# Optimization experiments

Measured on AMD Instinct MI355X. Metric: run time of the kernel, lower is better.

## Reference

```python
"""Hybrid streaming encoder trunk (YOCO-style dual path), one inference step for two request groups.

Layers 0..N_A-1 (mixer A): macaron half-step SwiGLU -> multi-scale causal pooling mixer -> macaron half-step SwiGLU.
Layers N_A..DEPTH-1 (mixer B): macaron half-step SwiGLU -> multi-head latent attention reading ONE shared
compressed latent / decoupled rotary key computed from the stream after the last A layer -> macaron half-step SwiGLU.
All token mixing is chunk-causal with CHUNK = 64.

Inputs:
  x_prompt    (BATCH, SEQ, D_MODEL)         first SEQ frames of BATCH new streams (positions 0..SEQ-1)
  x_sample    (DEC_BATCH, DEC_SEQ, D_MODEL) next frames of DEC_BATCH running streams (positions PAST_LEN..)
  state_pool  (N_A, DEC_BATCH, POOL_STATE, D_MODEL) last 15 normed pooling-mixer input rows per A layer
  cache_ckv   (DEC_BATCH, PAST_LEN, KV_LORA)   shared MLA compressed latent rows of the cached frames
  cache_krope (DEC_BATCH, PAST_LEN, QK_ROPE)   shared MLA decoupled rotary key rows (normed, rotated)
  followed by the weights.
Output tuple:
  (y_prompt (BATCH, SEQ, D_MODEL),
   y_sample (DEC_BATCH, DEC_SEQ, D_MODEL),
   new_pool_prompt (N_A, BATCH, POOL_STATE, D_MODEL),
   new_pool_sample (N_A, DEC_BATCH, POOL_STATE, D_MODEL),
   new_ckv_prompt (BATCH, SEQ, KV_LORA),
   new_krope_prompt (BATCH, SEQ, QK_ROPE),
   new_ckv_sample (DEC_BATCH, DEC_SEQ, KV_LORA),
   new_krope_sample (DEC_BATCH, DEC_SEQ, QK_ROPE))
"""
import jax, jax.numpy as jnp
from jax import lax

D_MODEL = 1024
BATCH = 32
SEQ = 2048
DEPTH = 4
DEC_BATCH = 8
DEC_SEQ = 32
PAST_LEN = 1024

CHUNK = 64
N_A = DEPTH // 2
N_B = DEPTH - N_A
POOL_WINDOWS = (2, 4, 8, 16)
N_POOL_GROUPS = len(POOL_WINDOWS)
POOL_GROUP = D_MODEL // N_POOL_GROUPS
POOL_STATE = max(POOL_WINDOWS) - 1
N_HEADS = D_MODEL // 128
QK_NOPE = 128
QK_ROPE = 64
V_HEAD = 128
KV_LORA = D_MODEL // 4
Q_LORA = 3 * D_MODEL // 8
D_FF = ((8 * D_MODEL // 3 + 127) // 128) * 128
ROPE_BASE = 10000.0
Q_BLOCK = 128
EPS = 1e-6
ATTN_SCALE = (QK_NOPE + QK_ROPE) ** -0.5


def rms_norm(x, g):
    xf = x.astype(jnp.float32)
    y = xf * lax.rsqrt(jnp.mean(xf * xf, axis=-1, keepdims=True) + EPS)
    return (y * g.astype(jnp.float32)).astype(x.dtype)


def swiglu(h, w_in, w_out):
    gate, up = jnp.split(h @ w_in, 2, axis=-1)
    return (jax.nn.silu(gate) * up) @ w_out


def rope(x, pos):
    half = x.shape[-1] // 2
    inv = ROPE_BASE ** (-(jnp.arange(0, x.shape[-1], 2, dtype=jnp.float32) / x.shape[-1]))
    ang = pos.astype(jnp.float32)[:, None] * inv[None, :]
    cos = jnp.cos(ang)[None, :, None, :]
    sin = jnp.sin(ang)[None, :, None, :]
    xf = x.astype(jnp.float32)
    x1, x2 = xf[..., :half], xf[..., half:]
    return jnp.concatenate([x1 * cos - x2 * sin, x2 * cos + x1 * sin], axis=-1).astype(x.dtype)


def pool_mix(h, prev, start, w_pool, scale):
    B, S, _ = h.shape
    ext = jnp.concatenate([prev.astype(h.dtype), h], axis=1)
    pos_ext = start - POOL_STATE + jnp.arange(POOL_STATE + S)
    extf = jnp.where((pos_ext >= 0)[None, :, None], ext.astype(jnp.float32), 0.0)
    cs = jnp.concatenate([jnp.zeros((B, 1, D_MODEL), jnp.float32), jnp.cumsum(extf, axis=1)], axis=1)
    pos = start + jnp.arange(S)
    end = cs[:, POOL_STATE + 1:]
    hf = h.astype(jnp.float32)
    diffs = []
    for g, w in enumerate(POOL_WINDOWS):
        lo, hi = g * POOL_GROUP, (g + 1) * POOL_GROUP
        begin = cs[:, POOL_STATE + 1 - w:POOL_STATE + 1 - w + S, lo:hi]
        cnt = jnp.minimum(pos + 1, w).astype(jnp.float32)[None, :, None]
        diffs.append((end[..., lo:hi] - begin) / cnt - hf[..., lo:hi])
    d = jnp.stack(diffs, axis=2).astype(h.dtype)
    out = jnp.einsum('bsgc,gcd->bsgd', d, w_pool).reshape(B, S, D_MODEL)
    return out * scale, ext[:, -POOL_STATE:]


def mla_shared_latent(x, pos, kv_norm, w_dkv, c_norm, w_kr, kr_norm):
    h = rms_norm(x, kv_norm)
    c = rms_norm(h @ w_dkv, c_norm)
    kr = rope(rms_norm(h @ w_kr, kr_norm)[:, :, None, :], pos)[:, :, 0]
    return c, kr


def mla_shared_kv(c_all, w_uk, kn_norm, w_uv):
    B, T, _ = c_all.shape
    k_nope = rms_norm((c_all @ w_uk).reshape(B, T, N_HEADS, QK_NOPE), kn_norm)
    v = (c_all @ w_uv).reshape(B, T, N_HEADS, V_HEAD)
    return k_nope, v


def mla_attend(h, pos, start, P, k_nope, k_rope, v, w_dq, q_lat_norm, w_uq, qn_norm, qr_norm, w_o):
    B, S, _ = h.shape
    q_lat = rms_norm(h @ w_dq, q_lat_norm)
    q = (q_lat @ w_uq).reshape(B, S, N_HEADS, QK_NOPE + QK_ROPE)
    q_nope = rms_norm(q[..., :QK_NOPE], qn_norm)
    q_rope = rope(rms_norm(q[..., QK_NOPE:], qr_norm), pos)
    outs = []
    for qb in range(-(-S // Q_BLOCK)):
        q0 = qb * Q_BLOCK
        q1 = min(S, q0 + Q_BLOCK)
        nk = P + q1
        s = (jnp.einsum('bqhd,bkhd->bhqk', q_nope[:, q0:q1], k_nope[:, :nk], preferred_element_type=jnp.float32)
             + jnp.einsum('bqhr,bkr->bhqk', q_rope[:, q0:q1], k_rope[:, :nk], preferred_element_type=jnp.float32)) * ATTN_SCALE
        qc = (start + jnp.arange(q0, q1)) // CHUNK
        kc = (start - P + jnp.arange(nk)) // CHUNK
        s = jnp.where((kc[None, :] <= qc[:, None])[None, None], s, -jnp.inf)
        p = jax.nn.softmax(s, axis=-1)
        outs.append(jnp.einsum('bhqk,bkhd->bqhd', p.astype(v.dtype), v[:, :nk]))
    o = jnp.concatenate(outs, axis=1).reshape(B, S, N_HEADS * V_HEAD)
    return o @ w_o


def trunk(x, pool_prev, ckv_past, kr_past, start,
          ffn1_norm, ffn1_w_in, ffn1_w_out, mix_norm, ffn2_norm, ffn2_w_in, ffn2_w_out,
          pool_w, pool_scale, kv_norm, w_dkv, c_norm, w_kr, kr_norm, w_uk, kn_norm, w_uv,
          w_dq, q_lat_norm, w_uq, qn_norm, qr_norm, w_o):
    B, S, _ = x.shape
    P = ckv_past.shape[1]
    pos = start + jnp.arange(S, dtype=jnp.int32)
    new_pool = []
    c_new = kr_new = k_nope = k_rope = v = None
    for layer in range(DEPTH):
        if layer == N_A:
            c_new, kr_new = mla_shared_latent(x, pos, kv_norm, w_dkv, c_norm, w_kr, kr_norm)
            c_all = jnp.concatenate([ckv_past.astype(c_new.dtype), c_new], axis=1)
            k_rope = jnp.concatenate([kr_past.astype(kr_new.dtype), kr_new], axis=1)
            k_nope, v = mla_shared_kv(c_all, w_uk, kn_norm, w_uv)
        x = x + 0.5 * swiglu(rms_norm(x, ffn1_norm[layer]), ffn1_w_in[layer], ffn1_w_out[layer])
        h = rms_norm(x, mix_norm[layer])
        if layer < N_A:
            m, st = pool_mix(h, pool_prev[layer], start, pool_w[layer], pool_scale[layer])
            new_pool.append(st)
        else:
            i = layer - N_A
            m = mla_attend(h, pos, start, P, k_nope, k_rope, v, w_dq[i], q_lat_norm[i], w_uq[i],
                           qn_norm[i], qr_norm[i], w_o[i])
        x = x + m
        x = x + 0.5 * swiglu(rms_norm(x, ffn2_norm[layer]), ffn2_w_in[layer], ffn2_w_out[layer])
    return x, jnp.stack(new_pool, axis=0), c_new, kr_new


def setup_inputs(seed: int = 0) -> dict:
    key = jax.random.key(seed)
    ks = jax.random.split(key, 40)
    f32 = jnp.float32
    nrm = lambda k, shape, s: jax.random.normal(k, shape, f32) * s
    gain = lambda k, shape: 1.0 + 0.01 * jax.random.normal(k, shape, f32)
    HQ = N_HEADS * (QK_NOPE + QK_ROPE)
    return {
        'x_prompt': nrm(ks[0], (BATCH, SEQ, D_MODEL), 1.0),
        'x_sample': nrm(ks[1], (DEC_BATCH, DEC_SEQ, D_MODEL), 1.0),
        'state_pool': nrm(ks[2], (N_A, DEC_BATCH, POOL_STATE, D_MODEL), 1.0),
        'cache_ckv': nrm(ks[3], (DEC_BATCH, PAST_LEN, KV_LORA), 1.0),
        'cache_krope': nrm(ks[4], (DEC_BATCH, PAST_LEN, QK_ROPE), 1.0),
        'ffn1_norm': gain(ks[5], (DEPTH, D_MODEL)),
        'ffn1_w_in': nrm(ks[6], (DEPTH, D_MODEL, 2 * D_FF), D_MODEL ** -0.5),
        'ffn1_w_out': nrm(ks[7], (DEPTH, D_FF, D_MODEL), D_FF ** -0.5),
        'mix_norm': gain(ks[8], (DEPTH, D_MODEL)),
        'ffn2_norm': gain(ks[9], (DEPTH, D_MODEL)),
        'ffn2_w_in': nrm(ks[10], (DEPTH, D_MODEL, 2 * D_FF), D_MODEL ** -0.5),
        'ffn2_w_out': nrm(ks[11], (DEPTH, D_FF, D_MODEL), D_FF ** -0.5),
        'pool_w': nrm(ks[12], (N_A, N_POOL_GROUPS, POOL_GROUP, POOL_GROUP), POOL_GROUP ** -0.5),
        'pool_scale': 0.5 + 0.05 * jax.random.normal(ks[13], (N_A, D_MODEL), f32),
        'kv_norm': gain(ks[14], (D_MODEL,)),
        'w_dkv': nrm(ks[15], (D_MODEL, KV_LORA), D_MODEL ** -0.5),
        'c_norm': gain(ks[16], (KV_LORA,)),
        'w_kr': nrm(ks[17], (D_MODEL, QK_ROPE), D_MODEL ** -0.5),
        'kr_norm': gain(ks[18], (QK_ROPE,)),
        'w_uk': nrm(ks[19], (KV_LORA, N_HEADS * QK_NOPE), KV_LORA ** -0.5),
        'kn_norm': gain(ks[20], (QK_NOPE,)),
        'w_uv': nrm(ks[21], (KV_LORA, N_HEADS * V_HEAD), KV_LORA ** -0.5),
        'w_dq': nrm(ks[22], (N_B, D_MODEL, Q_LORA), D_MODEL ** -0.5),
        'q_lat_norm': gain(ks[23], (N_B, Q_LORA)),
        'w_uq': nrm(ks[24], (N_B, Q_LORA, HQ), Q_LORA ** -0.5),
        'qn_norm': gain(ks[25], (N_B, QK_NOPE)),
        'qr_norm': gain(ks[26], (N_B, QK_ROPE)),
        'w_o': nrm(ks[27], (N_B, N_HEADS * V_HEAD, D_MODEL), (N_HEADS * V_HEAD) ** -0.5),
    }


def reference(x_prompt, x_sample, state_pool, cache_ckv, cache_krope,
              ffn1_norm, ffn1_w_in, ffn1_w_out, mix_norm, ffn2_norm, ffn2_w_in, ffn2_w_out,
              pool_w, pool_scale, kv_norm, w_dkv, c_norm, w_kr, kr_norm, w_uk, kn_norm, w_uv,
              w_dq, q_lat_norm, w_uq, qn_norm, qr_norm, w_o):
    Bp = x_prompt.shape[0]
    pool_prev_p = jnp.zeros((N_A, Bp, POOL_STATE, D_MODEL), x_prompt.dtype)
    ckv_prev_p = jnp.zeros((Bp, 0, KV_LORA), x_prompt.dtype)
    kr_prev_p = jnp.zeros((Bp, 0, QK_ROPE), x_prompt.dtype)
    y_prompt, new_pool_prompt, new_ckv_prompt, new_krope_prompt = trunk(
        x_prompt, pool_prev_p, ckv_prev_p, kr_prev_p, 0,
        ffn1_norm, ffn1_w_in, ffn1_w_out, mix_norm, ffn2_norm, ffn2_w_in, ffn2_w_out,
        pool_w, pool_scale, kv_norm, w_dkv, c_norm, w_kr, kr_norm, w_uk, kn_norm, w_uv,
        w_dq, q_lat_norm, w_uq, qn_norm, qr_norm, w_o)
    y_sample, new_pool_sample, new_ckv_sample, new_krope_sample = trunk(
        x_sample, state_pool, cache_ckv, cache_krope, cache_ckv.shape[1],
        ffn1_norm, ffn1_w_in, ffn1_w_out, mix_norm, ffn2_norm, ffn2_w_in, ffn2_w_out,
        pool_w, pool_scale, kv_norm, w_dkv, c_norm, w_kr, kr_norm, w_uk, kn_norm, w_uv,
        w_dq, q_lat_norm, w_uq, qn_norm, qr_norm, w_o)
    return (y_prompt, y_sample, new_pool_prompt, new_pool_sample,
            new_ckv_prompt, new_krope_prompt, new_ckv_sample, new_krope_sample)
```

## Files before the change

### kernel.hip

```cpp
#include <hip/hip_runtime.h>
#include <hip/hip_cooperative_groups.h>
#include <cstdio>
#include <cstdint>
namespace cg = cooperative_groups;

#define LAS __attribute__((address_space(3)))
#ifndef DUP_FFNIN
#define DUP_FFNIN 1
#endif
#ifndef DUP_ATT
#define DUP_ATT 1
#endif
#ifndef DUP_P0
#define DUP_P0 1
#endif
typedef unsigned short bf16_t;
typedef short bf16x8 __attribute__((ext_vector_type(8)));
typedef float f32x4 __attribute__((ext_vector_type(4)));
typedef float f32x2 __attribute__((ext_vector_type(2)));
typedef float f32x16 __attribute__((ext_vector_type(16)));
typedef unsigned u32x4 __attribute__((ext_vector_type(4)));
typedef unsigned u32x2 __attribute__((ext_vector_type(2)));

constexpr int DM = 1024, FF = 2816, TP = 65536, TS = 256, T = TP + TS, SEQ = 2048, NBATCH = 32, DBATCH = 8, DSEQ = 32, PAST = 1024;
constexpr int SKEY = 1088;
constexpr int TALL = TP + DBATCH * SKEY;
constexpr int KVL = 256, QL = 384, HQ = 1536, NH = 8, LATW = 320;
constexpr float EPS = 1e-6f;
constexpr int NTHREADS = 512;
constexpr int LDS_BYTES = 131072 + 1024;

constexpr size_t OUT_Y = 0;
constexpr size_t OUT_POOL_P = (size_t)T * DM;
constexpr size_t OUT_POOL_S = OUT_POOL_P + (size_t)2 * 32 * 15 * 1024;
constexpr size_t OUT_CKV_P = OUT_POOL_S + (size_t)2 * 8 * 15 * 1024;
constexpr size_t OUT_KR_P = OUT_CKV_P + (size_t)TP * 256;
constexpr size_t OUT_CKV_S = OUT_KR_P + (size_t)TP * 64;
constexpr size_t OUT_KR_S = OUT_CKV_S + (size_t)TS * 256;

constexpr size_t SZ_WIN = (size_t)5632 * 1024 * 2, SZ_WOUT = (size_t)1024 * 2816 * 2;
constexpr size_t WS_WIN = 0;
constexpr size_t WS_WOUT = WS_WIN + 8 * SZ_WIN;
constexpr size_t WS_WPOOL = WS_WOUT + 8 * SZ_WOUT;
constexpr size_t WS_WDKV = WS_WPOOL + (size_t)2 * 1024 * 256 * 2;
constexpr size_t WS_WUK = WS_WDKV + (size_t)512 * 1024 * 2;
constexpr size_t WS_WUV = WS_WUK + (size_t)1024 * 256 * 2;
constexpr size_t WS_WDQ = WS_WUV + (size_t)1024 * 256 * 2;
constexpr size_t WS_WUQ = WS_WDQ + (size_t)2 * 512 * 1024 * 2;
constexpr size_t WS_WO = WS_WUQ + (size_t)2 * 1536 * 384 * 2;
constexpr size_t WS_XB = WS_WO + (size_t)2 * 1024 * 1024 * 2;
constexpr size_t WS_H = WS_XB + (size_t)T * 1024 * 2;
constexpr size_t SZ_H = (size_t)T * FF * 2;
constexpr size_t WS_D = WS_H;
constexpr size_t WS_LATRAW = WS_H;
constexpr size_t WS_CALL = WS_H + (size_t)T * LATW * 4;
constexpr size_t WS_Q = WS_H;
constexpr size_t WS_O = WS_H + (size_t)T * HQ * 2;
constexpr size_t WS_DQRAW = WS_O;
constexpr size_t WS_KN = WS_H + SZ_H;
constexpr size_t WS_VT = WS_KN + (size_t)TALL * 1024 * 2;
constexpr size_t WS_KR = WS_VT + (size_t)TALL * 1024 * 2;
constexpr size_t WS_QLAT = WS_KR + (size_t)TALL * 64 * 2;
constexpr size_t WS_SSQ = WS_QLAT + (size_t)T * QL * 2;
constexpr size_t WS_ROPE = WS_SSQ + (size_t)2 * 16 * T * 4;
constexpr size_t WS_END = WS_ROPE + (size_t)2 * 2048 * 32 * 4;
static_assert(WS_O + (size_t)T * 1024 * 2 <= WS_H + SZ_H, "Q+O overlay");
static_assert(WS_CALL + (size_t)TALL * 256 * 2 <= WS_H + SZ_H, "latent overlay");
static_assert(WS_END <= (size_t)1 << 30, "workspace");

struct Params {
    const float* in[28];
    float* out;
    unsigned char* ws;
};

typedef __bf16 bf16x2_t __attribute__((ext_vector_type(2)));
__device__ __forceinline__ unsigned cvt_pk_bf16(float lo, float hi) { const f32x2 v = {lo, hi}; const bf16x2_t r = __builtin_convertvector(v, bf16x2_t); return __builtin_bit_cast(unsigned, r); }
__device__ __forceinline__ float bf2f(unsigned short b) { return __uint_as_float(((unsigned)b) << 16); }
__device__ __forceinline__ float bflo(unsigned w) { return __uint_as_float(w << 16); }
__device__ __forceinline__ float bfhi(unsigned w) { return __uint_as_float(w & 0xffff0000u); }
__device__ __forceinline__ float fast_rsqrt(float x) { return 1.0f / sqrtf(x); }
__device__ __forceinline__ float silu_mul(float g, float u) { return g * __builtin_amdgcn_rcpf(1.0f + __builtin_amdgcn_exp2f(-1.4426950408889634f * g)) * u; }

namespace pg8 {
constexpr int BM = 256, BK = 64, HALF = 128, HTB = HALF * BK * 2, STAGE_BYTES = 8 * HTB, NXCD = 8, WGM = 8;
__device__ __forceinline__ int lds_byte(int r, int c) { const int st = (r >> 4) * 2 + (c >> 5), rr = r & 15, cc = c & 31, ob = rr * 64 + cc * 2; return st * 1024 + (ob ^ (((ob >> 9) & 1) << 5)); }
__device__ __forceinline__ void stage_rc(int b, int& R, int& C) { const int st = b / 1024, sb = b % 1024, swz = sb ^ (((sb >> 9) & 1) << 5); R = (st >> 1) * 16 + swz / 64; C = (st & 1) * 32 + (swz % 64) / 2; }
__device__ __forceinline__ int perm32(int rho) { const int n = rho >> 4, i = rho & 15; return 8 * (i >> 2) + 4 * n + (i & 3); }

struct Unit { int pm, pn; };
struct Gemm { const bf16_t* A; const bf16_t* Bt; int lda, ldb, K, nM, nN; size_t a_pn_stride; };

struct StaticOrder {
    int nM, nN, nwg, G, c;
    __device__ void init(int nM_, int nN_, int G_, int c_) { nM = nM_; nN = nN_; nwg = nM * nN; G = G_; c = c_; }
    __device__ bool next(int i, Unit& u) const {
        const long L = (long)i * G + c; if (L >= nwg) return false;
        int wgid = (int)L; { const int q = nwg / NXCD, r = nwg % NXCD, xcd = wgid % NXCD, off = wgid / NXCD; wgid = (xcd < r ? xcd * (q + 1) : r * (q + 1) + (xcd - r) * q) + off; }
        const int nig = WGM * nN, gid = wgid / nig, fm = gid * WGM, gsz = (nM - fm) < WGM ? (nM - fm) : WGM;
        u.pm = fm + ((wgid % nig) % gsz); u.pn = (wgid % nig) / gsz; return true;
    }
};


__device__ __forceinline__ float row_rstd(const float* ssq, int row, int fq) {
    float s = 0.f;
#pragma unroll
    for (int j = 0; j < 4; ++j) s += ssq[(size_t)(4 * fq + j) * T + row];
    s += __shfl_xor(s, 16); s += __shfl_xor(s, 32);
    return fast_rsqrt(s * (1.0f / 1024.0f) + EPS);
}

struct EpiSwiglu {
    static constexpr bool PERM = true;
    bf16_t* H; const float* ssq;
    __device__ __forceinline__ void operator()(const f32x4 (&acc)[2][2][4][2], const Unit& u, int wr, int wc, int fr_, int fq_) const {
        int fr = fr_, fq = fq_; asm volatile("" : "+v"(fr), "+v"(fq));
        const int row0 = u.pm * BM + wr * 64 + fr;
#pragma unroll
        for (int ai = 0; ai < 2; ++ai)
#pragma unroll
            for (int m = 0; m < 4; ++m) {
                const int row = row0 + ai * HALF + m * 16;
                const float r = row_rstd(ssq, row, fq);
                const f32x4 g0 = acc[ai][0][m][0] * r, g1 = acc[ai][0][m][1] * r, u0 = acc[ai][1][m][0] * r, u1 = acc[ai][1][m][1] * r;
                u32x4 w;
                w.x = cvt_pk_bf16(silu_mul(g0[0], u0[0]), silu_mul(g0[1], u0[1]));
                w.y = cvt_pk_bf16(silu_mul(g0[2], u0[2]), silu_mul(g0[3], u0[3]));
                w.z = cvt_pk_bf16(silu_mul(g1[0], u1[0]), silu_mul(g1[1], u1[1]));
                w.w = cvt_pk_bf16(silu_mul(g1[2], u1[2]), silu_mul(g1[3], u1[3]));
                *(u32x4*)(H + (size_t)row * FF + u.pn * 128 + wc * 32 + 8 * fq) = w;
            }
    }
};

struct EpiResid {
    static constexpr bool PERM = false;
    const float* res0; const float* res1; float* out; bf16_t* xb; float* ssq; const float* colscale; float cs;
    __device__ __forceinline__ void operator()(const f32x4 (&acc)[2][2][4][2], const Unit& u, int wr, int wc, int fr_, int fq_) const {
        int fr = fr_, fq = fq_; asm volatile("" : "+v"(fr), "+v"(fq));
        const int row0 = u.pm * BM + wr * 64 + fr;
#pragma unroll
        for (int ai = 0; ai < 2; ++ai)
#pragma unroll
            for (int m = 0; m < 4; ++m) {
                const int row = row0 + ai * HALF + m * 16;
                const float* rp = (row < TP) ? res0 + (size_t)row * DM : res1 + (size_t)(row - TP) * DM;
                float sq = 0.f;
#pragma unroll
                for (int bj = 0; bj < 2; ++bj)
#pragma unroll
                    for (int n = 0; n < 2; ++n) {
                        const int col = u.pn * BM + bj * HALF + wc * 32 + n * 16 + 4 * fq;
                        const f32x4 rv = *(const f32x4*)(rp + col);
                        f32x4 sc = (f32x4){cs, cs, cs, cs};
                        if (colscale) sc = *(const f32x4*)(colscale + col);
                        const f32x4 v = rv + acc[ai][bj][m][n] * sc;
                        *(f32x4*)(out + (size_t)row * DM + col) = v;
                        u32x2 w; w.x = cvt_pk_bf16(v[0], v[1]); w.y = cvt_pk_bf16(v[2], v[3]);
                        *(u32x2*)(xb + (size_t)row * DM + col) = w;
                        sq += (v[0] * v[0] + v[1] * v[1]) + (v[2] * v[2] + v[3] * v[3]);
                    }
                sq += __shfl_xor(sq, 16); sq += __shfl_xor(sq, 32);
                if (fq == 0) ssq[(size_t)(u.pn * 4 + wc) * T + row] = sq;
            }
    }
};

struct EpiRawF32 {
    static constexpr bool PERM = false;
    float* O; int ldc; int ncols; const float* ssq;
    __device__ __forceinline__ void operator()(const f32x4 (&acc)[2][2][4][2], const Unit& u, int wr, int wc, int fr_, int fq_) const {
        int fr = fr_, fq = fq_; asm volatile("" : "+v"(fr), "+v"(fq));
        const int row0 = u.pm * BM + wr * 64 + fr;
#pragma unroll
        for (int ai = 0; ai < 2; ++ai)
#pragma unroll
            for (int m = 0; m < 4; ++m) {
                const int row = row0 + ai * HALF + m * 16;
                const float r = row_rstd(ssq, row, fq);
#pragma unroll
                for (int bj = 0; bj < 2; ++bj)
#pragma unroll
                    for (int n = 0; n < 2; ++n) {
                        const int col = u.pn * BM + bj * HALF + wc * 32 + n * 16 + 4 * fq;
                        if (col < ncols) *(f32x4*)(O + (size_t)row * ldc + col) = acc[ai][bj][m][n] * r;
                    }
            }
    }
};

struct EpiRawBf16 {
    static constexpr bool PERM = true;
    bf16_t* O; int ldc;
    __device__ __forceinline__ void operator()(const f32x4 (&acc)[2][2][4][2], const Unit& u, int wr, int wc, int fr_, int fq_) const {
        int fr = fr_, fq = fq_; asm volatile("" : "+v"(fr), "+v"(fq));
        const int row0 = u.pm * BM + wr * 64 + fr;
#pragma unroll
        for (int ai = 0; ai < 2; ++ai)
#pragma unroll
            for (int m = 0; m < 4; ++m) {
                bf16_t* rowp = O + (size_t)(row0 + ai * HALF + m * 16) * ldc + u.pn * BM + wc * 32 + 8 * fq;
#pragma unroll
                for (int bj = 0; bj < 2; ++bj) {
                    const f32x4 v0 = acc[ai][bj][m][0], v1 = acc[ai][bj][m][1];
                    u32x4 w; w.x = cvt_pk_bf16(v0[0], v0[1]); w.y = cvt_pk_bf16(v0[2], v0[3]); w.z = cvt_pk_bf16(v1[0], v1[1]); w.w = cvt_pk_bf16(v1[2], v1[3]);
                    *(u32x4*)(rowp + bj * HALF) = w;
                }
            }
    }
};

template <class Epi>
__device__ __forceinline__ void gemm_phase(LAS unsigned char* lds, const Gemm g, const StaticOrder& S, const Epi& E) {
    int tid = threadIdx.x; asm volatile("" : "+v"(tid));
    const int wid = __builtin_amdgcn_readfirstlane(tid >> 6), lane = tid & 63, wr = wid >> 2, wc = wid & 3, fr = lane & 15, fq = lane >> 4;
    const int K = g.K, nt = K / BK;
    unsigned voffA[2], voffB[2];
// ... 367 lines not shown
            u32x4* pn = (u32x4*)(qh + sub * 16); u32x4* pr = (u32x4*)(qh + 128 + sub * 8);
            float v[16], rv[8];
            unpack16(a[q], b[q], v);
            rv[0] = bflo(rw[q].x); rv[1] = bfhi(rw[q].x); rv[2] = bflo(rw[q].y); rv[3] = bfhi(rw[q].y); rv[4] = bflo(rw[q].z); rv[5] = bfhi(rw[q].z); rv[6] = bflo(rw[q].w); rv[7] = bfhi(rw[q].w);
            float s = 0.f, s2 = 0.f;
#pragma unroll
            for (int j = 0; j < 16; ++j) s += v[j] * v[j];
#pragma unroll
            for (int j = 0; j < 8; ++j) s2 += rv[j] * rv[j];
            s += __shfl_xor(s, 1); s += __shfl_xor(s, 2); s += __shfl_xor(s, 4);
            s2 += __shfl_xor(s2, 1); s2 += __shfl_xor(s2, 2); s2 += __shfl_xor(s2, 4);
            const float rn = fast_rsqrt(s * (1.0f / 128.0f) + EPS), rr = fast_rsqrt(s2 * (1.0f / 64.0f) + EPS);
            u32x4 oa, ob;
            oa.x = cvt_pk_bf16(v[0] * rn * gn[0], v[1] * rn * gn[1]); oa.y = cvt_pk_bf16(v[2] * rn * gn[2], v[3] * rn * gn[3]);
            oa.z = cvt_pk_bf16(v[4] * rn * gn[4], v[5] * rn * gn[5]); oa.w = cvt_pk_bf16(v[6] * rn * gn[6], v[7] * rn * gn[7]);
            ob.x = cvt_pk_bf16(v[8] * rn * gn[8], v[9] * rn * gn[9]); ob.y = cvt_pk_bf16(v[10] * rn * gn[10], v[11] * rn * gn[11]);
            ob.z = cvt_pk_bf16(v[12] * rn * gn[12], v[13] * rn * gn[13]); ob.w = cvt_pk_bf16(v[14] * rn * gn[14], v[15] * rn * gn[15]);
            pn[0] = oa; pn[1] = ob;
            float o[8];
#pragma unroll
            for (int j = 0; j < 8; ++j) {
                const float me = rv[j] * rr * gr[j];
                const float other = __shfl_xor(me, 4);
                const float cs = (j < 4) ? c0[q][j & 3] : c1[q][j & 3], sn = (j < 4) ? n0[q][j & 3] : n1[q][j & 3];
                o[j] = ((sub < 4) ? (me * cs - other * sn) : (me * cs + other * sn)) * SC;
            }
            u32x4 orr; orr.x = cvt_pk_bf16(o[0], o[1]); orr.y = cvt_pk_bf16(o[2], o[3]); orr.z = cvt_pk_bf16(o[4], o[5]); orr.w = cvt_pk_bf16(o[6], o[7]);
            pr[0] = orr;
        }
    }
}

#define MFMA32(a, b, c) __builtin_amdgcn_mfma_f32_32x32x16_bf16((a), (b), (c), 0, 0, 0)
constexpr int KSTR = 400, VSTR = 144, KBUF = 64 * KSTR, VBUF = 128 * VSTR, ABUF = KBUF + VBUF;
__device__ __forceinline__ void attn_phase(const Params& p, LAS unsigned char* lds, int G, int c) {
    int tid = threadIdx.x; asm volatile("" : "+v"(tid));
    const int wid = __builtin_amdgcn_readfirstlane(tid >> 6), lane = tid & 63, l32 = lane & 31, hi = lane >> 5;
    const bf16_t* Q = (const bf16_t*)(p.ws + WS_Q); const bf16_t* KN = (const bf16_t*)(p.ws + WS_KN); const bf16_t* KR = (const bf16_t*)(p.ws + WS_KR);
    const bf16_t* VT = (const bf16_t*)(p.ws + WS_VT); bf16_t* O = (bf16_t*)(p.ws + WS_O);
    for (int idx = c; idx < 2048 + 64; idx += G) {
        int h, qrow0, krow0, ntiles, wave_last; bool partial;
        if (idx < 2048) { const int bh = idx & 255, r = idx >> 8, qblk = (r & 1) ? (r >> 1) : 7 - (r >> 1), b = bh >> 3; h = bh & 7;
            qrow0 = b * SEQ + qblk * 256; krow0 = b * SEQ; ntiles = 4 * qblk + 4; wave_last = 4 * qblk + (wid >> 1); partial = false; }
        else { const int s = idx - 2048, b = s >> 3; h = s & 7; qrow0 = TP + b * DSEQ; krow0 = TP + b * SKEY; ntiles = 17; wave_last = (wid == 0) ? 16 : -1; partial = true; }
        const bool active = wave_last >= 0;
        bf16x8 qf[12];
        if (active) {
            const bf16_t* qp = Q + (size_t)(qrow0 + wid * 32 + l32) * HQ + h * 192 + hi * 8;
#pragma unroll
            for (int kk = 0; kk < 12; ++kk) qf[kk] = *(const bf16x8*)(qp + kk * 16);
        } else {
#pragma unroll
            for (int kk = 0; kk < 12; ++kk) qf[kk] = (bf16x8){0, 0, 0, 0, 0, 0, 0, 0};
        }
        f32x16 o[4];
#pragma unroll
        for (int d = 0; d < 4; ++d)
#pragma unroll
            for (int r = 0; r < 16; ++r) o[d][r] = 0.f;
        float mrun = -INFINITY, lsum = 0.f;
        const int kp0 = tid, kp1 = tid + 512;
        const int rk = tid >> 3, rc = tid & 7;
        const int vp0 = tid, vp1 = tid + 512;
        const bf16_t* gk0 = KN + (size_t)(krow0 + (kp0 >> 4)) * 1024 + h * 128 + (kp0 & 15) * 8;
        const bf16_t* gk1 = KN + (size_t)(krow0 + (kp1 >> 4)) * 1024 + h * 128 + (kp1 & 15) * 8;
        const bf16_t* gr = KR + (size_t)(krow0 + rk) * 64 + rc * 8;
        const bf16_t* gv0 = VT + (size_t)(h * 128 + (vp0 >> 3)) * TALL + krow0 + (vp0 & 7) * 8;
        const bf16_t* gv1 = VT + (size_t)(h * 128 + (vp1 >> 3)) * TALL + krow0 + (vp1 & 7) * 8;
        const int lk0 = (kp0 >> 4) * KSTR + (kp0 & 15) * 16, lk1 = (kp1 >> 4) * KSTR + (kp1 & 15) * 16, lr = rk * KSTR + 256 + rc * 16;
        const int lv0 = KBUF + (vp0 >> 3) * VSTR + ((vp0 & 7) >> 1) * 32 + 8 * (vp0 & 1);
        const int lv1 = KBUF + (vp1 >> 3) * VSTR + ((vp1 & 7) >> 1) * 32 + 8 * (vp1 & 1);
        u32x4 sk0, sk1, sr, sv0, sv1;
#define ATT_LOAD(t) do { sk0 = *(const u32x4*)(gk0 + (size_t)(t) * 64 * 1024); sk1 = *(const u32x4*)(gk1 + (size_t)(t) * 64 * 1024); sr = *(const u32x4*)(gr + (size_t)(t) * 64 * 64); \
                         sv0 = *(const u32x4*)(gv0 + (t) * 64); sv1 = *(const u32x4*)(gv1 + (t) * 64); } while (0)
#define ATT_WRITE(bufp) do { LAS unsigned char* _b = (bufp); *(LAS u32x4*)(_b + lk0) = sk0; *(LAS u32x4*)(_b + lk1) = sk1; *(LAS u32x4*)(_b + lr) = sr; \
                         *(LAS u32x2*)(_b + lv0) = (u32x2){sv0.x, sv0.y}; *(LAS u32x2*)(_b + lv0 + 16) = (u32x2){sv0.z, sv0.w}; \
                         *(LAS u32x2*)(_b + lv1) = (u32x2){sv1.x, sv1.y}; *(LAS u32x2*)(_b + lv1 + 16) = (u32x2){sv1.z, sv1.w}; } while (0)
        ATT_LOAD(0);
        ATT_WRITE(lds);
        __syncthreads();
        for (int t = 0; t < ntiles; ++t) {
            LAS unsigned char* buf = lds + (t & 1) * ABUF;
            if (t + 1 < ntiles) ATT_LOAD(t + 1);
            if (t <= wave_last) {
                f32x16 s0, s1;
#pragma unroll
                for (int r = 0; r < 16; ++r) { s0[r] = 0.f; s1[r] = 0.f; }
                const LAS unsigned char* kb = buf + l32 * KSTR + hi * 16;
#pragma unroll
                for (int kk = 0; kk < 12; ++kk) {
                    const bf16x8 a0 = *(const LAS bf16x8*)(kb + kk * 32);
                    const bf16x8 a1 = *(const LAS bf16x8*)(kb + 32 * KSTR + kk * 32);
                    s0 = MFMA32(a0, qf[kk], s0);
                    s1 = MFMA32(a1, qf[kk], s1);
                }
                if (partial && t == ntiles - 1) {
#pragma unroll
                    for (int r = 0; r < 16; ++r) s1[r] = -INFINITY;
                }
                float mx = s0[0];
#pragma unroll
                for (int r = 1; r < 16; ++r) mx = fmaxf(mx, s0[r]);
#pragma unroll
                for (int r = 0; r < 16; ++r) mx = fmaxf(mx, s1[r]);
                mx = fmaxf(mx, __shfl_xor(mx, 32));
                const float mnew = fmaxf(mrun, mx);
                const float alpha = __builtin_amdgcn_exp2f(mrun - mnew);
                mrun = mnew;
                float rs = 0.f;
#pragma unroll
                for (int r = 0; r < 16; ++r) { s0[r] = __builtin_amdgcn_exp2f(s0[r] - mnew); s1[r] = __builtin_amdgcn_exp2f(s1[r] - mnew); rs += s0[r] + s1[r]; }
                lsum = lsum * alpha + rs;
#pragma unroll
                for (int d = 0; d < 4; ++d)
#pragma unroll
                    for (int r = 0; r < 16; ++r) o[d][r] *= alpha;
                bf16x8 pf[4];
                {
                    u32x4 w;
                    w.x = cvt_pk_bf16(s0[0], s0[1]); w.y = cvt_pk_bf16(s0[2], s0[3]); w.z = cvt_pk_bf16(s0[4], s0[5]); w.w = cvt_pk_bf16(s0[6], s0[7]); pf[0] = __builtin_bit_cast(bf16x8, w);
                    w.x = cvt_pk_bf16(s0[8], s0[9]); w.y = cvt_pk_bf16(s0[10], s0[11]); w.z = cvt_pk_bf16(s0[12], s0[13]); w.w = cvt_pk_bf16(s0[14], s0[15]); pf[1] = __builtin_bit_cast(bf16x8, w);
                    w.x = cvt_pk_bf16(s1[0], s1[1]); w.y = cvt_pk_bf16(s1[2], s1[3]); w.z = cvt_pk_bf16(s1[4], s1[5]); w.w = cvt_pk_bf16(s1[6], s1[7]); pf[2] = __builtin_bit_cast(bf16x8, w);
                    w.x = cvt_pk_bf16(s1[8], s1[9]); w.y = cvt_pk_bf16(s1[10], s1[11]); w.z = cvt_pk_bf16(s1[12], s1[13]); w.w = cvt_pk_bf16(s1[14], s1[15]); pf[3] = __builtin_bit_cast(bf16x8, w);
                }
                const LAS unsigned char* vb = buf + KBUF + l32 * VSTR + hi * 16;
#pragma unroll
                for (int d = 0; d < 4; ++d)
#pragma unroll
                    for (int ks = 0; ks < 4; ++ks) {
                        const bf16x8 vf = *(const LAS bf16x8*)(vb + d * 32 * VSTR + ks * 32);
                        o[d] = MFMA32(vf, pf[ks], o[d]);
                    }
            }
            if (t + 1 < ntiles) ATT_WRITE(lds + ((t + 1) & 1) * ABUF);
            __syncthreads();
        }
        if (active) {
            const float l = lsum + __shfl_xor(lsum, 32);
            const float inv = 1.0f / l;
            bf16_t* op = O + (size_t)(qrow0 + wid * 32 + l32) * DM + h * 128 + 4 * hi;
#pragma unroll
            for (int d = 0; d < 4; ++d)
#pragma unroll
                for (int g4 = 0; g4 < 4; ++g4) {
                    u32x2 w; w.x = cvt_pk_bf16(o[d][4 * g4] * inv, o[d][4 * g4 + 1] * inv); w.y = cvt_pk_bf16(o[d][4 * g4 + 2] * inv, o[d][4 * g4 + 3] * inv);
                    *(u32x2*)(op + d * 32 + 8 * g4) = w;
                }
        }
#undef ATT_LOAD
#undef ATT_WRITE
    }
}

__global__ void __launch_bounds__(NTHREADS, 2) yoco_fwd(Params p) {
    extern __shared__ __attribute__((aligned(16))) unsigned char lds_raw[];
    LAS unsigned char* lds = (LAS unsigned char*)lds_raw;
    cg::grid_group grid = cg::this_grid();
    const int G = gridDim.x, c = blockIdx.x;
    unsigned char* ws = p.ws;
    bf16_t* xb = (bf16_t*)(ws + WS_XB); bf16_t* Hb = (bf16_t*)(ws + WS_H);
    float* ssqb = (float*)(ws + WS_SSQ);
    float* xo = p.out;
    int cur = 0;

    for (int rep = 0; rep < DUP_P0; ++rep) { phase0(p, lds, G, c); if (rep + 1 < DUP_P0) __syncthreads(); }
    grid.sync();

    for (int l = 0; l < 4; ++l) {
        for (int hf = 0; hf < 2; ++hf) {
            if (hf == 1) {
                if (l < 2) {
#ifndef NO_PP
                    pool_prep(p, l, ssqb + (size_t)cur * 16 * T, lds, G, c);
#endif
                    grid.sync();
                    {
                        pg8::Gemm g{(const bf16_t*)(ws + WS_D), (const bf16_t*)(ws + WS_WPOOL) + (size_t)l * 1024 * 256, 256, 256, 256, T / 256, 4, (size_t)T * 256 * 2};
                        pg8::StaticOrder S; S.init(T / 256, 4, G, c);
                        pg8::EpiResid E{xo, xo + (size_t)TP * DM, xo, xb, ssqb + (size_t)(cur ^ 1) * 16 * T, p.in[13] + l * DM, 1.0f};
#ifndef NO_EPIRESID
                        pg8::gemm_phase<pg8::EpiResid>(lds, g, S, E);
#endif
                    }
                    cur ^= 1;
                    grid.sync();
                } else {
                    const int i = l - 2;
                    {
                        pg8::Gemm g{xb, (const bf16_t*)(ws + WS_WDQ) + (size_t)i * 512 * 1024, 1024, 1024, 1024, T / 256, 2, 0};
                        pg8::StaticOrder S; S.init(T / 256, 2, G, c);
                        pg8::EpiRawF32 E{(float*)(ws + WS_DQRAW), QL, QL, ssqb + (size_t)cur * 16 * T};
#ifndef NO_EPIRAWF32
                        pg8::gemm_phase<pg8::EpiRawF32>(lds, g, S, E);
#endif
                    }
                    grid.sync();
#ifndef NO_EW
                    qlat_norm(p, G, c);
#endif
                    grid.sync();
                    {
                        pg8::Gemm g{(const bf16_t*)(ws + WS_QLAT), (const bf16_t*)(ws + WS_WUQ) + (size_t)i * 1536 * 384, 384, 384, 384, T / 256, 6, 0};
                        pg8::StaticOrder S; S.init(T / 256, 6, G, c);
                        pg8::EpiRawBf16 E{(bf16_t*)(ws + WS_Q), HQ};
#ifndef NO_EPIRAWBF16
                        pg8::gemm_phase<pg8::EpiRawBf16>(lds, g, S, E);
#endif
                    }
                    grid.sync();
#ifndef NO_QA
                    q_assemble(p, i, G, c);
#endif
                    grid.sync();
                    for (int rep = 0; rep < DUP_ATT; ++rep) attn_phase(p, lds, G, c);
                    grid.sync();
                    {
                        pg8::Gemm g{(const bf16_t*)(ws + WS_O), (const bf16_t*)(ws + WS_WO) + (size_t)i * 1024 * 1024, 1024, 1024, 1024, T / 256, 4, 0};
                        pg8::StaticOrder S; S.init(T / 256, 4, G, c);
                        pg8::EpiResid E{xo, xo + (size_t)TP * DM, xo, xb, ssqb + (size_t)(cur ^ 1) * 16 * T, nullptr, 1.0f};
#ifndef NO_EPIRESID
                        pg8::gemm_phase<pg8::EpiResid>(lds, g, S, E);
#endif
                    }
                    cur ^= 1;
                    grid.sync();
                }
            }
            {
                pg8::Gemm g{xb, (const bf16_t*)(ws + WS_WIN + (size_t)(2 * l + hf) * SZ_WIN), 1024, 1024, 1024, T / 256, 22, 0};
                pg8::StaticOrder S; S.init(T / 256, 22, G, c);
                pg8::EpiSwiglu E{Hb, ssqb + (size_t)cur * 16 * T};
                for (int rep = 0; rep < DUP_FFNIN; ++rep) pg8::gemm_phase<pg8::EpiSwiglu>(lds, g, S, E);
            }
            grid.sync();
            {
                pg8::Gemm g{Hb, (const bf16_t*)(ws + WS_WOUT + (size_t)(2 * l + hf) * SZ_WOUT), FF, FF, FF, T / 256, 4, 0};
                pg8::StaticOrder S; S.init(T / 256, 4, G, c);
                const bool first = (l == 0 && hf == 0);
                pg8::EpiResid E{first ? p.in[0] : xo, first ? p.in[1] : xo + (size_t)TP * DM, xo, xb, ssqb + (size_t)(cur ^ 1) * 16 * T, nullptr, 0.5f};
#ifndef NO_EPIRESID
                pg8::gemm_phase<pg8::EpiResid>(lds, g, S, E);
#endif
            }
            cur ^= 1;
            grid.sync();
        }
        if (l == 1) {
            {
                pg8::Gemm g{xb, (const bf16_t*)(ws + WS_WDKV), 1024, 1024, 1024, T / 256, 2, 0};
                pg8::StaticOrder S; S.init(T / 256, 2, G, c);
                pg8::EpiRawF32 E{(float*)(ws + WS_LATRAW), LATW, LATW, ssqb + (size_t)cur * 16 * T};
#ifndef NO_EPIRAWF32
                pg8::gemm_phase<pg8::EpiRawF32>(lds, g, S, E);
#endif
            }
            grid.sync();
#ifndef NO_EW
            latent_norm(p, G, c);
#endif
            grid.sync();
            {
                pg8::Gemm g{(const bf16_t*)(ws + WS_CALL), (const bf16_t*)(ws + WS_WUK), 256, 256, 256, TALL / 256, 4, 0};
                pg8::StaticOrder S; S.init(TALL / 256, 4, G, c);
                pg8::EpiRawBf16 E{(bf16_t*)(ws + WS_KN), 1024};
#ifndef NO_EPIRAWBF16
                pg8::gemm_phase<pg8::EpiRawBf16>(lds, g, S, E);
#endif
            }
            {
                pg8::Gemm g{(const bf16_t*)(ws + WS_WUV), (const bf16_t*)(ws + WS_CALL), 256, 256, 256, 4, TALL / 256, 0};
                pg8::StaticOrder S; S.init(4, TALL / 256, G, c);
                pg8::EpiRawBf16 E{(bf16_t*)(ws + WS_VT), TALL};
#ifndef NO_EPIRAWBF16
                pg8::gemm_phase<pg8::EpiRawBf16>(lds, g, S, E);
#endif
            }
            grid.sync();
#ifndef NO_KA
            k_assemble(p, G, c);
#endif
            grid.sync();
        }
    }
}

extern "C" void kernel_launch(void* const* d_in, const int* in_sizes, int n_in, void* d_out, int out_size, void* d_ws, size_t ws_size, hipStream_t stream) {
    static int grid_blocks = 0;
    if (grid_blocks == 0) {
        if (n_in != 28 || ws_size < WS_END) { fprintf(stderr, "kernel_launch: unexpected n_in %d or ws_size %zu (need %zu)\n", n_in, ws_size, (size_t)WS_END); }
        int dev = 0, cus = 0, per_cu = 0;
        hipGetDevice(&dev);
        hipDeviceGetAttribute(&cus, hipDeviceAttributeMultiprocessorCount, dev);
        if (hipFuncSetAttribute((const void*)yoco_fwd, hipFuncAttributeMaxDynamicSharedMemorySize, LDS_BYTES) != hipSuccess) fprintf(stderr, "kernel_launch: hipFuncSetAttribute failed\n");
        if (hipOccupancyMaxActiveBlocksPerMultiprocessor(&per_cu, (const void*)yoco_fwd, NTHREADS, LDS_BYTES) != hipSuccess || per_cu < 1) { fprintf(stderr, "kernel_launch: occupancy query gave %d\n", per_cu); per_cu = 1; }
        (void)hipGetLastError();
        grid_blocks = cus * 1;
        if (grid_blocks <= 0) grid_blocks = 256;
    }
    Params p{};
    for (int i = 0; i < 28; ++i) p.in[i] = (const float*)d_in[i];
    p.out = (float*)d_out; p.ws = (unsigned char*)d_ws;
    void* args[] = {&p};
    hipError_t e = hipLaunchCooperativeKernel((const void*)yoco_fwd, dim3(grid_blocks), dim3(NTHREADS), args, LDS_BYTES, stream);
    if (e != hipSuccess) fprintf(stderr, "cooperative launch failed: %s (grid %d)\n", hipGetErrorString(e), grid_blocks);
}
```

Measured before the change: 14.21 ms.

## Replace cooperative grid.sync with hierarchical per-XCD atomic barrier

```diff
diff --git a/kernel.hip b/kernel.hip
--- a/kernel.hip
+++ b/kernel.hip
@@ -10,6 +10,9 @@
 #endif
 #ifndef DUP_ATT
 #define DUP_ATT 1
+#endif
+#ifndef DUP_SYNC
+#define DUP_SYNC 1
 #endif
 #ifndef DUP_P0
 #define DUP_P0 1
@@ -63,7 +66,8 @@
 constexpr size_t WS_QLAT = WS_KR + (size_t)TALL * 64 * 2;
 constexpr size_t WS_SSQ = WS_QLAT + (size_t)T * QL * 2;
 constexpr size_t WS_ROPE = WS_SSQ + (size_t)2 * 16 * T * 4;
-constexpr size_t WS_END = WS_ROPE + (size_t)2 * 2048 * 32 * 4;
+constexpr size_t WS_BAR = WS_ROPE + (size_t)2 * 2048 * 32 * 4;
+constexpr size_t WS_END = WS_BAR + 16384;
 static_assert(WS_O + (size_t)T * 1024 * 2 <= WS_H + SZ_H, "Q+O overlay");
 static_assert(WS_CALL + (size_t)TALL * 256 * 2 <= WS_H + SZ_H, "latent overlay");
 static_assert(WS_END <= (size_t)1 << 30, "workspace");
@@ -737,6 +741,67 @@
     }
 }
 
+#define XB_TMO      128
+#define XB_XCNT(j)  (256  + 64 * (j))
+#define XB_XSUB(j)  (1280 + 64 * (j))
+#define XB_XGEN(j)  (2304 + 64 * (j))
+#define XB_TOP      3328
+#define XB_TOPGEN   3392
+#define XCD_BAR_WORDS 3456
+#define XB_SPIN_CAP (1u << 18)
+__device__ __forceinline__ unsigned xb_ld(unsigned* p)              { return __hip_atomic_load(p, __ATOMIC_RELAXED, __HIP_MEMORY_SCOPE_AGENT); }
+__device__ __forceinline__ unsigned xb_add(unsigned* p, unsigned v) { return __hip_atomic_fetch_add(p, v, __ATOMIC_RELAXED, __HIP_MEMORY_SCOPE_AGENT); }
+__device__ __forceinline__ unsigned xb_xcc_id() { return (unsigned)__builtin_amdgcn_s_getreg((3 << 11) | 20) & 0xFu; }
+#define XB_SPIN(cond, bar) do { unsigned _sp = 0; while (cond) { __builtin_amdgcn_s_sleep(1); \
+    if ((++_sp & 255u) == 0u) { if (xb_ld(&(bar)[XB_TMO])) break; if (_sp > XB_SPIN_CAP) { atomicAdd(&(bar)[XB_TMO], 1u); break; } } } } while (0)
+struct XcdBarrier { unsigned* bar; unsigned x; volatile LAS unsigned* st; };
+__device__ __forceinline__ XcdBarrier xcd_barrier_post(unsigned* bar, volatile LAS unsigned* st) {
+    XcdBarrier b; b.bar = bar; b.x = xb_xcc_id(); b.st = st;
+    if (threadIdx.x == 0) (void)xb_add(&bar[XB_XCNT(b.x)], 1u);
+    return b;
+}
+__device__ __forceinline__ void xcd_barrier_complete(unsigned* bar, unsigned x, unsigned& nloc, unsigned& nx) {
+    const unsigned G = gridDim.x * gridDim.y * gridDim.z;
+    unsigned sum, cnt, mine, sp = 0u;
+    for (;;) {
+        sum = 0u; cnt = 0u; mine = 0u;
+#pragma unroll
+        for (unsigned j = 0; j < 16; ++j) { const unsigned c = xb_ld(&bar[XB_XCNT(j)]); sum += c; cnt += (c > 0u) ? 1u : 0u; mine = (j == x) ? c : mine; }
+        if (sum == G) break;
+        __builtin_amdgcn_s_sleep(1);
+        if ((++sp & 255u) == 0u) { if (xb_ld(&bar[XB_TMO])) break; if (sp > XB_SPIN_CAP) { atomicAdd(&bar[XB_TMO], 1u); break; } }
+    }
+    nloc = mine > 0u ? mine : 1u; nx = cnt > 0u ? cnt : 1u;
+}
+__device__ __forceinline__ void xcd_barrier(const XcdBarrier& b) {
+    asm volatile("s_waitcnt vmcnt(0)" ::: "memory");
+    __syncthreads();
+    if (threadIdx.x == 0) {
+        unsigned* bar = b.bar;
+        __builtin_amdgcn_s_waitcnt(0);
+        unsigned nloc = b.st[0], nx = b.st[1];
+        if (nloc == 0u) { xcd_barrier_complete(bar, b.x, nloc, nx); b.st[0] = nloc; b.st[1] = nx; }
+        const unsigned old = xb_add(&bar[XB_XSUB(b.x)], 1u);
+        const unsigned gen = old / nloc;
+        if (old + 1u == (gen + 1u) * nloc) {
+            __builtin_amdgcn_fence(__ATOMIC_RELEASE, "agent");
+            asm volatile("s_waitcnt vmcnt(0)" ::: "memory");
+            const unsigned og = xb_add(&bar[XB_TOP], 1u);
+            const unsigned tg = og / nx;
+            if (og + 1u == (tg + 1u) * nx) xb_add(&bar[XB_TOPGEN], 1u);
+            else XB_SPIN(xb_ld(&bar[XB_TOPGEN]) == tg, bar);
+            __builtin_amdgcn_fence(__ATOMIC_ACQUIRE, "agent");
+            xb_add(&bar[XB_XGEN(b.x)], 1u);
+            asm volatile("s_waitcnt vmcnt(0)" ::: "memory");
+        } else {
+            XB_SPIN(xb_ld(&bar[XB_XGEN(b.x)]) == gen, bar);
+            __builtin_amdgcn_fence(__ATOMIC_ACQUIRE, "agent");
+            asm volatile("s_waitcnt vmcnt(0)" ::: "memory");
+        }
+    }
+    __syncthreads();
+}
+
 __global__ void __launch_bounds__(NTHREADS, 2) yoco_fwd(Params p) {
     extern __shared__ __attribute__((aligned(16))) unsigned char lds_raw[];
     LAS unsigned char* lds = (LAS unsigned char*)lds_raw;
@@ -747,9 +812,14 @@
     float* ssqb = (float*)(ws + WS_SSQ);
     float* xo = p.out;
     int cur = 0;
+    volatile LAS unsigned* bst = (volatile LAS unsigned*)(lds + 131072);
+    if (threadIdx.x < 4) bst[threadIdx.x] = 0u;
+    __syncthreads();
+    XcdBarrier xbar = xcd_barrier_post((unsigned*)(ws + WS_BAR), bst);
 
     for (int rep = 0; rep < DUP_P0; ++rep) { phase0(p, lds, G, c); if (rep + 1 < DUP_P0) __syncthreads(); }
     grid.sync();
+#define GRID_BAR() xcd_barrier(xbar)
 
     for (int l = 0; l < 4; ++l) {
         for (int hf = 0; hf < 2; ++hf) {
@@ -758,7 +828,7 @@
 #ifndef NO_PP
                     pool_prep(p, l, ssqb + (size_t)cur * 16 * T, lds, G, c);
 #endif
-                    grid.sync();
+                    GRID_BAR();
                     {
                         pg8::Gemm g{(const bf16_t*)(ws + WS_D), (const bf16_t*)(ws + WS_WPOOL) + (size_t)l * 1024 * 256, 256, 256, 256, T / 256, 4, (size_t)T * 256 * 2};
                         pg8::StaticOrder S; S.init(T / 256, 4, G, c);
@@ -768,7 +838,7 @@
 #endif
                     }
                     cur ^= 1;
-                    grid.sync();
+                    GRID_BAR();
                 } else {
                     const int i = l - 2;
                     {
@@ -779,11 +849,11 @@
                         pg8::gemm_phase<pg8::EpiRawF32>(lds, g, S, E);
 #endif
                     }
-                    grid.sync();
+                    GRID_BAR();
 #ifndef NO_EW
                     qlat_norm(p, G, c);
 #endif
-                    grid.sync();
+                    GRID_BAR();
                     {
                         pg8::Gemm g{(const bf16_t*)(ws + WS_QLAT), (const bf16_t*)(ws + WS_WUQ) + (size_t)i * 1536 * 384, 384, 384, 384, T / 256, 6, 0};
                         pg8::StaticOrder S; S.init(T / 256, 6, G, c);
@@ -792,13 +862,13 @@
                         pg8::gemm_phase<pg8::EpiRawBf16>(lds, g, S, E);
 #endif
                     }
-                    grid.sync();
+                    GRID_BAR();
 #ifndef NO_QA
                     q_assemble(p, i, G, c);
 #endif
-                    grid.sync();
+                    GRID_BAR();
                     for (int rep = 0; rep < DUP_ATT; ++rep) attn_phase(p, lds, G, c);
-                    grid.sync();
+                    GRID_BAR();
                     {
                         pg8::Gemm g{(const bf16_t*)(ws + WS_O), (const bf16_t*)(ws + WS_WO) + (size_t)i * 1024 * 1024, 1024, 1024, 1024, T / 256, 4, 0};
                         pg8::StaticOrder S; S.init(T / 256, 4, G, c);
@@ -808,7 +878,7 @@
 #endif
                     }
                     cur ^= 1;
-                    grid.sync();
+                    GRID_BAR();
                 }
             }
             {
@@ -817,7 +887,7 @@
                 pg8::EpiSwiglu E{Hb, ssqb + (size_t)cur * 16 * T};
                 for (int rep = 0; rep < DUP_FFNIN; ++rep) pg8::gemm_phase<pg8::EpiSwiglu>(lds, g, S, E);
             }
-            grid.sync();
+            GRID_BAR();
             {
                 pg8::Gemm g{Hb, (const bf16_t*)(ws + WS_WOUT + (size_t)(2 * l + hf) * SZ_WOUT), FF, FF, FF, T / 256, 4, 0};
                 pg8::StaticOrder S; S.init(T / 256, 4, G, c);
@@ -828,7 +898,7 @@
 #endif
             }
             cur ^= 1;
-            grid.sync();
+            GRID_BAR();
         }
         if (l == 1) {
             {
@@ -839,11 +909,11 @@
                 pg8::gemm_phase<pg8::EpiRawF32>(lds, g, S, E);
 #endif
             }
-            grid.sync();
+            GRID_BAR();
 #ifndef NO_EW
             latent_norm(p, G, c);
 #endif
-            grid.sync();
+            GRID_BAR();
             {
                 pg8::Gemm g{(const bf16_t*)(ws + WS_CALL), (const bf16_t*)(ws + WS_WUK), 256, 256, 256, TALL / 256, 4, 0};
                 pg8::StaticOrder S; S.init(TALL / 256, 4, G, c);
@@ -860,11 +930,11 @@
                 pg8::gemm_phase<pg8::EpiRawBf16>(lds, g, S, E);
 #endif
             }
-            grid.sync();
+            GRID_BAR();
 #ifndef NO_KA
             k_assemble(p, G, c);
 #endif
-            grid.sync();
+            GRID_BAR();
         }
     }
 }
@@ -882,6 +952,7 @@
         grid_blocks = cus * 1;
         if (grid_blocks <= 0) grid_blocks = 256;
     }
+    if (hipMemsetAsync((char*)d_ws + WS_BAR, 0, 16384, stream) != hipSuccess) fprintf(stderr, "kernel_launch: memset of barrier words failed\n");
     Params p{};
     for (int i = 0; i < 28; ++i) p.in[i] = (const float*)d_in[i];
     p.out = (float*)d_out; p.ws = (unsigned char*)d_ws;
```

After: 13.65 ms. 4.0% less time.
